# Kernel tuning notes

Measured on AMD Instinct MI355X. Metric: run time of the kernel, lower is better.

Reference implementation:

```python
"""Hybrid bidirectional encoder layer (Griffin-style gated parallel branches).

Per layer (adaLN conditioning from c on every sub-layer):
  1. macaron half-step SwiGLU FFN (pre-RMSNorm, residual weight 1/2)
  2. token mixing: one combined input projection, columns partitioned into
       [Fourier channel groups | MLA q-latent | MLA kv-latent | MLA rotary key | 2 branch gates]
     branch A: real part of 2-D DFT over (positions, group channels) per channel group, linear map to D_MODEL
     branch B: multi-head latent attention (low-rank q and kv, decoupled shared rotary key), bidirectional,
               swept over 128-query blocks, projected to D_MODEL
     merge: per-channel sigmoid gates (one per branch) from the normalised input, sum, one output projection
  3. macaron half-step SwiGLU FFN
Final RMSNorm.

Inputs: x (BATCH, SEQ, D_MODEL) f32, c (BATCH, D_MODEL) f32, positions (BATCH, SEQ) int32,
per-layer weights stacked on a leading DEPTH axis. Output: (BATCH, SEQ, D_MODEL).
"""
import jax, jax.numpy as jnp
from jax import lax

D_MODEL = 1024
BATCH = 4
SEQ = 8192
DEPTH = 1

FOURIER_GROUPS = 4
FOURIER_WIDTH = D_MODEL // 2
FOURIER_GROUP_DIM = FOURIER_WIDTH // FOURIER_GROUPS
MLA_HEADS = 8
QK_NOPE_DIM = 64
QK_ROPE_DIM = 32
V_HEAD_DIM = (D_MODEL // 2) // MLA_HEADS
Q_LORA_RANK = 384
KV_LORA_RANK = 256
Q_BLOCK = 128
ROPE_THETA = 10000.0
D_FF = 2816
NORM_EPS = 1e-6
N_ADA = 9
W_IN_COLS = FOURIER_WIDTH + Q_LORA_RANK + KV_LORA_RANK + QK_ROPE_DIM + 2 * D_MODEL
SPLIT_1 = FOURIER_WIDTH
SPLIT_2 = SPLIT_1 + Q_LORA_RANK
SPLIT_3 = SPLIT_2 + KV_LORA_RANK
SPLIT_4 = SPLIT_3 + QK_ROPE_DIM


def rms_norm(x, g):
    x32 = x.astype(jnp.float32)
    y = x32 * lax.rsqrt(jnp.mean(x32 * x32, axis=-1, keepdims=True) + NORM_EPS)
    return (y * g.astype(jnp.float32)).astype(x.dtype)


def modulate(h, shift, scale):
    return h * (1 + scale[:, None, :]) + shift[:, None, :]


def swiglu(h, w_gate, w_up, w_down):
    return (jax.nn.silu(h @ w_gate) * (h @ w_up)) @ w_down


def rope_tables(positions):
    half = QK_ROPE_DIM // 2
    inv_freq = 1.0 / (ROPE_THETA ** (jnp.arange(half, dtype=jnp.float32) * 2.0 / QK_ROPE_DIM))
    ang = positions.astype(jnp.float32)[..., None] * inv_freq
    return jnp.cos(ang), jnp.sin(ang)


def apply_rope(x, cos, sin):
    x32 = x.astype(jnp.float32)
    x1, x2 = jnp.split(x32, 2, axis=-1)
    out = jnp.concatenate([x1 * cos - x2 * sin, x2 * cos + x1 * sin], axis=-1)
    return out.astype(x.dtype)


def fourier_mix(u):
    b, s, _ = u.shape
    ug = u.reshape(b, s, FOURIER_GROUPS, FOURIER_GROUP_DIM).astype(jnp.float32)
    f = jnp.fft.fft2(ug, axes=(1, 3), norm="ortho").real
    return f.reshape(b, s, FOURIER_WIDTH).astype(u.dtype)


def mla_attention(q_lat, kv_lat, k_rope, positions, q_norm, w_q_up, kv_norm, w_kv_up):
    b, s, _ = q_lat.shape
    q = (rms_norm(q_lat, q_norm) @ w_q_up).reshape(b, s, MLA_HEADS, QK_NOPE_DIM + QK_ROPE_DIM)
    kv = (rms_norm(kv_lat, kv_norm) @ w_kv_up).reshape(b, s, MLA_HEADS, QK_NOPE_DIM + V_HEAD_DIM)
    q_nope, q_rot = q[..., :QK_NOPE_DIM], q[..., QK_NOPE_DIM:]
    k_nope, v = kv[..., :QK_NOPE_DIM], kv[..., QK_NOPE_DIM:]
    cos, sin = rope_tables(positions)
    q_rot = apply_rope(q_rot, cos[:, :, None, :], sin[:, :, None, :])
    k_rot = apply_rope(k_rope, cos, sin)
    sm_scale = (QK_NOPE_DIM + QK_ROPE_DIM) ** -0.5
    q_nope = q_nope * sm_scale
    q_rot = q_rot * sm_scale
    n_blk = s // Q_BLOCK
    qn_b = q_nope.reshape(b, n_blk, Q_BLOCK, MLA_HEADS, QK_NOPE_DIM).transpose(1, 0, 2, 3, 4)
    qr_b = q_rot.reshape(b, n_blk, Q_BLOCK, MLA_HEADS, QK_ROPE_DIM).transpose(1, 0, 2, 3, 4)

    def attend(blk):
        qn_i, qr_i = blk
        scores = (jnp.einsum('bqhd,bkhd->bhqk', qn_i, k_nope)
                  + jnp.einsum('bqhr,bkr->bhqk', qr_i, k_rot))
        p = jax.nn.softmax(scores.astype(jnp.float32), axis=-1).astype(v.dtype)
        return jnp.einsum('bhqk,bkhd->bqhd', p, v)

    o = lax.map(attend, (qn_b, qr_b))
    return o.transpose(1, 0, 2, 3, 4).reshape(b, s, MLA_HEADS * V_HEAD_DIM)


def setup_inputs(seed: int = 0) -> dict:
    key = jax.random.key(seed)
    ks = jax.random.split(key, 24)
    f32 = jnp.float32

    def w(k, shape, fan_in, gain=1.0):
        return (jax.random.normal(k, shape, f32) * (gain * fan_in ** -0.5)).astype(f32)

    def gain(k, shape):
        return 1.0 + 0.02 * jax.random.normal(k, shape, f32)

    L, D = DEPTH, D_MODEL
    x = jax.random.normal(ks[0], (BATCH, SEQ, D), f32)
    c = jax.random.normal(ks[1], (BATCH, D), f32)
    offs = jax.random.randint(ks[2], (BATCH, 1), 0, 1024, dtype=jnp.int32)
    positions = (offs + jnp.arange(SEQ, dtype=jnp.int32)[None, :]).astype(jnp.int32)
    return {
        "x": x,
        "c": c,
        "positions": positions,
        "ada_w": w(ks[3], (L, D, N_ADA * D), D, 0.2),
        "ada_b": 0.02 * jax.random.normal(ks[4], (L, N_ADA * D), f32),
        "ffn1_norm": gain(ks[5], (L, D)),
        "ffn1_w_gate": w(ks[6], (L, D, D_FF), D),
        "ffn1_w_up": w(ks[7], (L, D, D_FF), D),
        "ffn1_w_down": w(ks[8], (L, D_FF, D), D_FF),
        "mix_norm": gain(ks[9], (L, D)),
        "w_in": w(ks[10], (L, D, W_IN_COLS), D),
        "q_norm": gain(ks[11], (L, Q_LORA_RANK)),
        "w_q_up": w(ks[12], (L, Q_LORA_RANK, MLA_HEADS * (QK_NOPE_DIM + QK_ROPE_DIM)), Q_LORA_RANK),
        "kv_norm": gain(ks[13], (L, KV_LORA_RANK)),
        "w_kv_up": w(ks[14], (L, KV_LORA_RANK, MLA_HEADS * (QK_NOPE_DIM + V_HEAD_DIM)), KV_LORA_RANK),
        "w_fourier_out": w(ks[15], (L, FOURIER_WIDTH, D), FOURIER_WIDTH),
        "w_mla_out": w(ks[16], (L, MLA_HEADS * V_HEAD_DIM, D), MLA_HEADS * V_HEAD_DIM),
        "w_out": w(ks[17], (L, D, D), D),
        "ffn2_norm": gain(ks[18], (L, D)),
        "ffn2_w_gate": w(ks[19], (L, D, D_FF), D),
        "ffn2_w_up": w(ks[20], (L, D, D_FF), D),
        "ffn2_w_down": w(ks[21], (L, D_FF, D), D_FF),
        "final_norm": gain(ks[22], (D,)),
    }


def reference(x, c, positions, ada_w, ada_b, ffn1_norm, ffn1_w_gate, ffn1_w_up, ffn1_w_down,
              mix_norm, w_in, q_norm, w_q_up, kv_norm, w_kv_up, w_fourier_out, w_mla_out, w_out,
              ffn2_norm, ffn2_w_gate, ffn2_w_up, ffn2_w_down, final_norm):
    c_act = jax.nn.silu(c)
    for l in range(DEPTH):
        mod = c_act @ ada_w[l] + ada_b[l]
        (sh1, sc1, g1, sh2, sc2, g2, sh3, sc3, g3) = jnp.split(mod, N_ADA, axis=-1)

        h = modulate(rms_norm(x, ffn1_norm[l]), sh1, sc1)
        x = x + 0.5 * g1[:, None, :] * swiglu(h, ffn1_w_gate[l], ffn1_w_up[l], ffn1_w_down[l])

        h = modulate(rms_norm(x, mix_norm[l]), sh2, sc2)
        z = h @ w_in[l]
        u_f, q_lat, kv_lat, k_rope, gate_logits = jnp.split(
            z, [SPLIT_1, SPLIT_2, SPLIT_3, SPLIT_4], axis=-1)
        y_a = fourier_mix(u_f) @ w_fourier_out[l]
        y_b = mla_attention(q_lat, kv_lat, k_rope, positions, q_norm[l], w_q_up[l],
                            kv_norm[l], w_kv_up[l]) @ w_mla_out[l]
        gate_a, gate_b = jnp.split(jax.nn.sigmoid(gate_logits), 2, axis=-1)
        y = (gate_a * y_a + gate_b * y_b) @ w_out[l]
        x = x + g2[:, None, :] * y

        h = modulate(rms_norm(x, ffn2_norm[l]), sh3, sc3)
        x = x + 0.5 * g3[:, None, :] * swiglu(h, ffn2_w_gate[l], ffn2_w_up[l], ffn2_w_down[l])
    return rms_norm(x, final_norm)
```

## Files before the change

### kernel.hip

```cpp
#include <hip/hip_runtime.h>
#include <cstdio>
#include <cstdint>

#define LAS __attribute__((address_space(3)))
#define GAS __attribute__((address_space(1)))
typedef unsigned short bf16_t;
typedef short bf16x8 __attribute__((ext_vector_type(8)));
typedef short s16x4 __attribute__((ext_vector_type(4)));
typedef float f32x4 __attribute__((ext_vector_type(4)));
typedef float f32x2 __attribute__((ext_vector_type(2)));
typedef float f32x16 __attribute__((ext_vector_type(16)));
typedef unsigned u32x4 __attribute__((ext_vector_type(4)));
typedef unsigned u32x2 __attribute__((ext_vector_type(2)));

#ifndef MK_SINGLE
#define MK_SINGLE 1
#endif

constexpr int BATCH = 4, SEQ = 8192, DM = 1024, MTOK = BATCH * SEQ, DFF = 2816, NADA = 9 * DM;
constexpr int NWIN = 3840;
constexpr int QLR = 384, KVLR = 256, NQ = 768, NKV = 1024, ZLW = 768;
constexpr float NORM_EPS = 1e-6f;
constexpr float SCQ = 0.10206207261596575f * 1.4426950408889634f;

// ... 236 lines not shown
            for (int m = 0; m < 4; ++m) { const int row = row0 + ai * HALF + m * 16; const f32x4 a = acc[ai][bj][m][0], b = acc[ai][bj][m][1];
              const f32x4 cs = *(const f32x4*)(rope + (size_t)row * 32 + 4 * fq), sn = *(const f32x4*)(rope + (size_t)row * 32 + 16 + 4 * fq);
              f32x4 oa, ob;
              oa[0] = a[0] * cs[0] - a[1] * sn[0]; oa[1] = a[1] * cs[0] + a[0] * sn[0]; oa[2] = a[2] * cs[1] - a[3] * sn[1]; oa[3] = a[3] * cs[1] + a[2] * sn[1];
              ob[0] = b[0] * cs[2] - b[1] * sn[2]; ob[1] = b[1] * cs[2] + b[0] * sn[2]; ob[2] = b[2] * cs[3] - b[3] * sn[3]; ob[3] = b[3] * cs[3] + b[2] * sn[3];
              *(u32x4*)(KR + (size_t)row * 32 + 8 * fq) = pack8(oa, ob); }
        }
      }
    }
  }
};
struct EpiQ { static constexpr bool PERM = true; bf16_t* Q; const float* rsq; const float* rope;
  __device__ __forceinline__ void operator()(const Acc& acc, const Unit& u, int wr, int wc, int fr, int fq) const {
    const int row0 = u.pm * BM + wr * 64 + fr;
#pragma unroll
    for (int ai = 0; ai < 2; ++ai)
#pragma unroll
      for (int m = 0; m < 4; ++m) { const unsigned row = (unsigned)(row0 + ai * HALF + m * 16); const float rs = rsqrtf(rsq[row] * (1.0f / QLR) + NORM_EPS);
#pragma unroll
        for (int bj = 0; bj < 2; ++bj) { const unsigned c0 = (unsigned)(u.pn * BM + bj * HALF + wc * 32 + 8 * fq), d = c0 % 96u;
          f32x4 a = acc[ai][bj][m][0] * rs, b = acc[ai][bj][m][1] * rs;
          if (d >= 64u) { const unsigned j0 = (d - 64u) >> 1; const f32x4 cs = *(const f32x4*)(rope + (row * 32u + j0)), sn = *(const f32x4*)(rope + (row * 32u + 16u + j0));
            f32x4 oa, ob;
            oa[0] = a[0] * cs[0] - a[1] * sn[0]; oa[1] = a[1] * cs[0] + a[0] * sn[0]; oa[2] = a[2] * cs[1] - a[3] * sn[1]; oa[3] = a[3] * cs[1] + a[2] * sn[1];
            ob[0] = b[0] * cs[2] - b[1] * sn[2]; ob[1] = b[1] * cs[2] + b[0] * sn[2]; ob[2] = b[2] * cs[3] - b[3] * sn[3]; ob[3] = b[3] * cs[3] + b[2] * sn[3];
            a = oa; b = ob; }
          *(u32x4*)(Q + (row * (unsigned)NQ + c0)) = pack8(a, b);
          asm volatile("" ::: "memory"); } }
  }
};
struct EpiKV { static constexpr bool PERM = true; bf16_t* KV; const float* rsq;
  __device__ __forceinline__ void operator()(const Acc& acc, const Unit& u, int wr, int wc, int fr, int fq) const {
    const int row0 = u.pm * BM + wr * 64 + fr;
#pragma unroll
    for (int ai = 0; ai < 2; ++ai)
#pragma unroll
      for (int m = 0; m < 4; ++m) { const int row = row0 + ai * HALF + m * 16; const float rs = rsqrtf(rsq[row] * (1.0f / KVLR) + NORM_EPS);
#pragma unroll
        for (int bj = 0; bj < 2; ++bj) { const int c0 = u.pn * BM + bj * HALF + wc * 32 + 8 * fq;
          *(u32x4*)(KV + (size_t)row * NKV + c0) = pack8(acc[ai][bj][m][0] * rs, acc[ai][bj][m][1] * rs); } }
  }
};
template <bool ADD, int GOFF> struct EpiMerge { static constexpr bool PERM = true; bf16_t* YM; const bf16_t* G;
  __device__ __forceinline__ void operator()(const Acc& acc, const Unit& u, int wr, int wc, int fr, int fq) const {
    const int row0 = u.pm * BM + wr * 64 + fr;
#pragma unroll
    for (int ai = 0; ai < 2; ++ai)
#pragma unroll
      for (int m = 0; m < 4; ++m) { const int row = row0 + ai * HALF + m * 16;
#pragma unroll
        for (int bj = 0; bj < 2; ++bj) { const int c0 = u.pn * BM + bj * HALF + wc * 32 + 8 * fq;
          const u32x4 gw = *(const u32x4*)(G + (size_t)row * 2048 + GOFF + c0);
          f32x4 a = acc[ai][bj][m][0], b = acc[ai][bj][m][1];
#ifndef DBG_NOGATE
          a[0] *= bf_lo(gw.x); a[1] *= bf_hi(gw.x); a[2] *= bf_lo(gw.y); a[3] *= bf_hi(gw.y); b[0] *= bf_lo(gw.z); b[1] *= bf_hi(gw.z); b[2] *= bf_lo(gw.w); b[3] *= bf_hi(gw.w);
#else
          a[0] += 1e-30f * bf_lo(gw.x);
#endif
          bf16_t* p = YM + (size_t)row * DM + c0;
          if (ADD) { const u32x4 t = *(const u32x4*)p;
            a[0] += bf_lo(t.x); a[1] += bf_hi(t.x); a[2] += bf_lo(t.y); a[3] += bf_hi(t.y); b[0] += bf_lo(t.z); b[1] += bf_hi(t.z); b[2] += bf_lo(t.w); b[3] += bf_hi(t.w); }
          *(u32x4*)p = pack8(a, b); } }
  }
};
}

namespace attn {
constexpr int SHM_V = 64 * 64 * 2, SHM_K = 64 * 256, LDS_BYTES = 2 * SHM_V + 2 * SHM_K + 8 * 64 * 4;
constexpr float THRL = 11.5f;
#define KSWZ(row, colB) ((row) * 256 + ((colB) ^ (((row) & 7) << 4)))
__device__ __forceinline__ int crow(int r, int hi) { return (r & 3) + 8 * (r >> 2) + 4 * hi; }
typedef short v4i16_t __attribute__((ext_vector_type(4)));
__device__ __forceinline__ s16x4 vtr(const LAS unsigned char* p) { return __builtin_bit_cast(s16x4, __builtin_amdgcn_ds_read_tr16_b64_v4i16((LAS v4i16_t*)p)); }
__device__ __forceinline__ int swap23(int k) { return (k & ~0xC) | ((k & 4) << 1) | ((k & 8) >> 1); }
__device__ __forceinline__ int v_rd_base(int lane) { return ((lane & 3) << 3) | (((lane >> 2) & 3) << 6) | (((lane >> 4) & 1) << 5) | (((lane >> 5) & 1) << 8); }
template <int NB> __device__ __forceinline__ int t_st(int k, int n) { const int kk = swap23(k); return ((kk >> 3) * NB + (n >> 5)) * 512 + ((kk & 7) * 32 + (n & 31)) * 2; }
template <int NB> __device__ __forceinline__ bf16x8 t_frag(const LAS unsigned char* base, int ks, int nb) {
  const s16x4 l = vtr(base + nb * 512 + ks * (1024 * NB)), h = vtr(base + nb * 512 + ks * (1024 * NB) + 512 * NB);
  return (bf16x8){l[0], l[1], l[2], l[3], h[0], h[1], h[2], h[3]};
}
template <int NB> __device__ __forceinline__ int t_stn(int k, int n) { return ((k >> 3) * NB + (n >> 5)) * 512 + ((k & 7) * 32 + (n & 31)) * 2; }
template <bool FIRST> __device__ __forceinline__ float partialSM(f32x16& p0, f32x16& p1, float& mhat, f32x16& negm) {
  float a = fmaxf(fmaxf(p0[0], p0[1]), p0[2]), b = fmaxf(fmaxf(p1[0], p1[1]), p1[2]);
#pragma unroll
  for (int r = 3; r < 15; r += 2) { a = fmaxf(fmaxf(a, p0[r]), p0[r + 1]); b = fmaxf(fmaxf(b, p1[r]), p1[r + 1]); }
  float pmax = fmaxf(fmaxf(a, b), fmaxf(p0[15], p1[15]));
  { auto rr = __builtin_amdgcn_permlane32_swap(__float_as_uint(pmax), __float_as_uint(pmax), false, false);
    pmax = fmaxf(__uint_as_float(rr[0]), __uint_as_float(rr[1])); }
  float alpha = 1.f;
  if (FIRST || !__builtin_expect(__all(pmax <= THRL), 1)) {
    const float dl = FIRST ? pmax : fmaxf(pmax, 0.f);
    mhat += dl;
#pragma unroll
    for (int r = 0; r < 16; ++r) { p0[r] -= dl; p1[r] -= dl; negm[r] = -mhat; }
    if (!FIRST) alpha = __builtin_amdgcn_exp2f(-dl);
  }
#pragma unroll
  for (int r = 0; r < 16; ++r) p0[r] = __builtin_amdgcn_exp2f(p0[r]);
  return alpha;
}
__device__ __forceinline__ void finishSM(f32x16& p0, f32x16& p1, bf16x8& pa0, bf16x8& pa1, bf16x8& pa2, bf16x8& pa3) {
#pragma unroll
  for (int r = 0; r < 16; ++r) p1[r] = __builtin_amdgcn_exp2f(p1[r]);
#define PK8(P, BASE, OUT) do { u32x4 w = {cvt_pk_bf16(P[BASE + 0], P[BASE + 1]), cvt_pk_bf16(P[BASE + 2], P[BASE + 3]), cvt_pk_bf16(P[BASE + 4], P[BASE + 5]), cvt_pk_bf16(P[BASE + 6], P[BASE + 7])}; \
    OUT = __builtin_bit_cast(bf16x8, w); } while (0)
  PK8(p0, 0, pa0); PK8(p0, 8, pa1); PK8(p1, 0, pa2); PK8(p1, 8, pa3);
#undef PK8
}
__device__ __forceinline__ void qkt(f32x16& p0, f32x16& p1, const LAS unsigned char* Ks, const bf16x8* qr, const f32x16& negm, int r32, int hi) {
#pragma unroll
  for (int d0 = 0; d0 < 6; ++d0) { const int cb = (d0 * 16 + hi * 8) * 2;
    const bf16x8 b0 = *(const LAS bf16x8*)(Ks + KSWZ(r32, cb));
    const bf16x8 b1 = *(const LAS bf16x8*)(Ks + KSWZ(32 + r32, cb));
    if (d0 == 0) { p0 = __builtin_amdgcn_mfma_f32_32x32x16_bf16(b0, qr[0], negm, 0, 0, 0); p1 = __builtin_amdgcn_mfma_f32_32x32x16_bf16(b1, qr[0], negm, 0, 0, 0); }
    else { p0 = __builtin_amdgcn_mfma_f32_32x32x16_bf16(b0, qr[d0], p0, 0, 0, 0); p1 = __builtin_amdgcn_mfma_f32_32x32x16_bf16(b1, qr[d0], p1, 0, 0, 0); } }
}
__device__ __forceinline__ void pv2(f32x16* o, f32x16& ol, const LAS unsigned char* vb, bf16x8 pa0, bf16x8 pa1, bf16x8 pa2, bf16x8 pa3) {
  const bf16x8 ones = {0x3F80, 0x3F80, 0x3F80, 0x3F80, 0x3F80, 0x3F80, 0x3F80, 0x3F80};
#pragma unroll
  for (int d0 = 0; d0 < 2; ++d0) {
    const bf16x8 v0 = t_frag<2>(vb, 0, d0), v1 = t_frag<2>(vb, 1, d0), v2 = t_frag<2>(vb, 2, d0), v3 = t_frag<2>(vb, 3, d0);
    o[d0] = __builtin_amdgcn_mfma_f32_32x32x16_bf16(pa0, v0, o[d0], 0, 0, 0);
    o[d0] = __builtin_amdgcn_mfma_f32_32x32x16_bf16(pa1, v1, o[d0], 0, 0, 0);
    o[d0] = __builtin_amdgcn_mfma_f32_32x32x16_bf16(pa2, v2, o[d0], 0, 0, 0);
    o[d0] = __builtin_amdgcn_mfma_f32_32x32x16_bf16(pa3, v3, o[d0], 0, 0, 0);
  }
  ol = __builtin_amdgcn_mfma_f32_32x32x16_bf16(pa0, ones, ol, 0, 0, 0);
  ol = __builtin_amdgcn_mfma_f32_32x32x16_bf16(pa1, ones, ol, 0, 0, 0);
  ol = __builtin_amdgcn_mfma_f32_32x32x16_bf16(pa2, ones, ol, 0, 0, 0);
  ol = __builtin_amdgcn_mfma_f32_32x32x16_bf16(pa3, ones, ol, 0, 0, 0);
}
__device__ __forceinline__ unsigned f2bf(float f) { unsigned u = __float_as_uint(f); return (u + 0x7fffu + ((u >> 16) & 1u)) >> 16; }

__device__ __forceinline__ void attn_unit(int b, int h, int qb, const bf16_t* Q, const bf16_t* KV, const bf16_t* KR, bf16_t* O, LAS unsigned char* lds, const int wid) {
  const int lane = fresh_lane(), tid = wid * 64 + lane, r32 = lane & 31, hi = lane >> 5;
  LAS unsigned char* V_lds = lds; LAS unsigned char* K_lds = lds + 2 * SHM_V;
  LAS float* ws = (LAS float*)(lds + 2 * SHM_V + 2 * SHM_K) + wid * 64; LAS float* li_l = ws; LAS float* al_l = ws + 32;
  float mhat = 0.f; f32x16 o[2] = {}; f32x16 ol = {}; f32x16 negm = {}; bf16x8 qr[6];
  const size_t tok0 = (size_t)b * SEQ;
  const bf16_t* Qw = Q + (tok0 + qb * 256 + wid * 32 + r32) * NQ + h * 96 + hi * 8;
#pragma unroll
  for (int d0 = 0; d0 < 6; ++d0) qr[d0] = *(const bf16x8*)(Qw + d0 * 16);
  const int srow = tid >> 3, sch = tid & 7;
  const bf16_t* kp = KV + (tok0 + srow) * NKV + h * 128 + sch * 8; const bf16_t* vp = kp + 64; const bf16_t* rp = KR + (tok0 + srow) * 32 + sch * 4;
  const int kst = KSWZ(srow, sch * 16), vst = t_stn<2>(srow, sch * 8), rst = KSWZ(srow, 128 + (sch >> 1) * 16) + (sch & 1) * 8;
  const LAS unsigned char* vb0 = V_lds + v_rd_base(lane);
  bf16x8 ksA, vsA, ksB, vsB; u32x2 rsA, rsB;
#define SLOAD(S, k0) do { ks##S = *(const bf16x8*)(kp + (size_t)(k0) * NKV); vs##S = *(const bf16x8*)(vp + (size_t)(k0) * NKV); rs##S = *(const u32x2*)(rp + (size_t)(k0) * 32); } while (0)
#define SWRITE(bf, S) do { *(LAS bf16x8*)(K_lds + (bf) * SHM_K + kst) = ks##S; *(LAS bf16x8*)(V_lds + (bf) * SHM_V + vst) = vs##S; *(LAS u32x2*)(K_lds + (bf) * SHM_K + rst) = rs##S; } while (0)
#define SWAIT() asm volatile("s_waitcnt vmcnt(3)" ::: "memory")
#define RESC(a) do { if (__any((a) != 1.f)) { if (hi == 0) al_l[r32] = (a); LDS_WAIT(); \
    _Pragma("unroll") for (int r = 0; r < 16; ++r) { const float f_ = al_l[crow(r, hi)]; o[0][r] *= f_; o[1][r] *= f_; ol[r] *= f_; } } } while (0)
#define SBAR() __builtin_amdgcn_sched_barrier(0)
  f32x16 pA0, pA1, pB0, pB1; float alA, alB; bf16x8 pa0, pa1, pa2, pa3; constexpr int NT = SEQ / 64;
  SLOAD(A, 0); VM_WAIT(); SWRITE(0, A); __syncthreads();
  qkt(pA0, pA1, K_lds, qr, negm, r32, hi); alA = partialSM<true>(pA0, pA1, mhat, negm);
  SLOAD(B, 64); SLOAD(A, 128);
  SWAIT(); SWRITE(1, B); __syncthreads();
  for (int j = 1; j + 1 < NT; j += 2) {
    SBAR(); qkt(pB0, pB1, K_lds + SHM_K, qr, negm, r32, hi);
    finishSM(pA0, pA1, pa0, pa1, pa2, pa3); SBAR();
    SLOAD(B, (j + 2) * 64); SBAR();
    pv2(o, ol, vb0, pa0, pa1, pa2, pa3); alB = partialSM<false>(pB0, pB1, mhat, negm);
    __syncthreads(); SWAIT(); SWRITE(0, A);
    RESC(alB); __syncthreads();
    SBAR(); qkt(pA0, pA1, K_lds, qr, negm, r32, hi);
    finishSM(pB0, pB1, pa0, pa1, pa2, pa3); SBAR();
    if (j + 3 < NT) SLOAD(A, (j + 3) * 64); SBAR();
    pv2(o, ol, vb0 + SHM_V, pa0, pa1, pa2, pa3); alA = partialSM<false>(pA0, pA1, mhat, negm);
    __syncthreads(); SWAIT(); SWRITE(1, B);
    RESC(alA); __syncthreads();
  }
  SBAR(); qkt(pB0, pB1, K_lds + SHM_K, qr, negm, r32, hi);
  finishSM(pA0, pA1, pa0, pa1, pa2, pa3); SBAR();
  pv2(o, ol, vb0, pa0, pa1, pa2, pa3); alB = partialSM<false>(pB0, pB1, mhat, negm);
  __syncthreads(); RESC(alB);
  finishSM(pB0, pB1, pa0, pa1, pa2, pa3); SBAR();
  pv2(o, ol, vb0 + SHM_V, pa0, pa1, pa2, pa3);
  float rli[16];
#pragma unroll
  for (int r = 0; r < 16; ++r) rli[r] = __builtin_amdgcn_rcpf(ol[r]);
  bf16_t* Ow = O + (tok0 + qb * 256 + wid * 32) * 512 + h * 64;
#pragma unroll
  for (int r = 0; r < 16; ++r) { const int orow = crow(r, hi);
#pragma unroll
    for (int d0 = 0; d0 < 2; ++d0) Ow[(size_t)orow * 512 + d0 * 32 + r32] = (bf16_t)f2bf(o[d0][r] * rli[r]); }
  VM_WAIT(); __syncthreads();
#undef SLOAD
#undef SWRITE
#undef SWAIT
#undef RESC
#undef SBAR
}
}

namespace fft {
using attn::crow; using attn::t_st; using attn::t_frag; using attn::v_rd_base; using attn::f2bf;
__device__ __forceinline__ int am64(int row, int k) { return row * 128 + ((((k >> 3) ^ (row & 7))) << 4) + (k & 7) * 2; }
__device__ __forceinline__ int am128(int row, int k) { return row * 256 + ((((k >> 3) ^ (row & 15))) << 4) + (k & 7) * 2; }
constexpr int T_OFF = 0, A_OFF = 65536, TWL_OFF = 65536 + 24576;
__device__ __forceinline__ void stage1(const bf16_t* V, bf16_t* Y, const bf16_t* c64  , const float* tw, LAS unsigned char* lds, int first, int stride, const int wid) {
  const int lane = fresh_lane(), tid = wid * 64 + lane, r32 = lane & 31, hi = lane >> 5;
  LAS unsigned char* T = lds + T_OFF; LAS unsigned char* A = lds + A_OFF; LAS f32x2* twl = (LAS f32x2*)(lds + TWL_OFF);
#pragma unroll
  for (int i = 0; i < 3; ++i) { const int idx = tid + 512 * i, mi = idx >> 9, ch = idx & 511, row = ch >> 3, kc = ch & 7;
    *(LAS u32x4*)(A + mi * 8192 + am64(row, kc * 8)) = *(const u32x4*)(c64 + mi * 4096 + row * 64 + kc * 8); }
  u32x4 st[8];
#define F1_LOAD(u) do { const int b_ = (u) >> 8, b2_ = ((u) >> 1) & 127, hf_ = (u) & 1; \
    _Pragma("unroll") for (int i = 0; i < 8; ++i) { const int idx = tid + 512 * i, a = idx >> 6, n = (idx & 63) * 8; const int gcol = (n < 256) ? hf_ * 256 + n : 512 + hf_ * 256 + (n - 256); \
      st[i] = *(const u32x4*)(V + ((size_t)b_ * SEQ + 128 * a + b2_) * 1024 + gcol); } } while (0)
  int u = first; if (u >= 1024) return;
  F1_LOAD(u);
  for (;;) {
    const int b = u >> 8, b2 = (u >> 1) & 127, hf = u & 1;
#pragma unroll
    for (int i = 0; i < 8; ++i) { const int idx = tid + 512 * i, a = idx >> 6, n = (idx & 63) * 8; *(LAS u32x4*)(T + t_st<16>(a, n)) = st[i]; }
    if (tid < 64) twl[tid] = *(const f32x2*)(tw + ((size_t)tid * 128 + b2) * 2);
    __syncthreads();
    const int un = u + stride; if (un < 1024) F1_LOAD(un);
    const LAS unsigned char* tb = T + v_rd_base(lane);
    {
      asm volatile("" ::: "memory");
      const int nbr = wid, nbi = 8 + wid;
      f32x16 ar[2] = {}, ai[2] = {};
#pragma unroll
      for (int ks = 0; ks < 4; ++ks) {
        const bf16x8 Br = t_frag<16>(tb, ks, nbr), Bi = t_frag<16>(tb, ks, nbi);
#pragma unroll
        for (int mb = 0; mb < 2; ++mb) { const int off = am64(32 * mb + r32, 16 * ks + 8 * hi);
          const bf16x8 Ac = *(const LAS bf16x8*)(A + off), As = *(const LAS bf16x8*)(A + 8192 + off), An = *(const LAS bf16x8*)(A + 16384 + off);
          ar[mb] = __builtin_amdgcn_mfma_f32_32x32x16_bf16(Ac, Br, ar[mb], 0, 0, 0); ar[mb] = __builtin_amdgcn_mfma_f32_32x32x16_bf16(As, Bi, ar[mb], 0, 0, 0);
          ai[mb] = __builtin_amdgcn_mfma_f32_32x32x16_bf16(Ac, Bi, ai[mb], 0, 0, 0); ai[mb] = __builtin_amdgcn_mfma_f32_32x32x16_bf16(An, Br, ai[mb], 0, 0, 0); }
      }
      const int colr = hf * 256 + 32 * wid + r32;
#pragma unroll
      for (int mb = 0; mb < 2; ++mb)
#pragma unroll
        for (int r = 0; r < 16; ++r) { const int c = 32 * mb + crow(r, hi); const f32x2 t = twl[c]; const float yr = ar[mb][r], yi = ai[mb][r];
          bf16_t* dst = Y + (((size_t)b * 64 + c) * 128 + b2) * 1024 + colr;
          dst[0] = (bf16_t)f2bf(yr * t.x + yi * t.y); dst[512] = (bf16_t)f2bf(yi * t.x - yr * t.y); }
    }
    __syncthreads();
    if (un >= 1024) break; u = un;
  }
#undef F1_LOAD
}
__device__ __forceinline__ void stage2(const bf16_t* Y, bf16_t* F, const bf16_t* c128  , LAS unsigned char* lds, int first, int stride, const int wid) {
  const int lane = fresh_lane(), tid = wid * 64 + lane, r32 = lane & 31, hi = lane >> 5;
  LAS unsigned char* T = lds + T_OFF; LAS unsigned char* A = lds + A_OFF;
#pragma unroll
  for (int i = 0; i < 8; ++i) { const int idx = tid + 512 * i, mi = idx >> 11, ch = idx & 2047, row = ch >> 4, kc = ch & 15;
    *(LAS u32x4*)(A + mi * 32768 + am128(row, kc * 8)) = *(const u32x4*)(c128 + mi * 16384 + row * 128 + kc * 8); }
  u32x4 st[8];
#define F2_LOAD(u) do { const int b_ = (u) >> 8, c_ = ((u) >> 2) & 63, qt_ = (u) & 3; \
    _Pragma("unroll") for (int i = 0; i < 8; ++i) { const int idx = tid + 512 * i, row = idx >> 5, n = (idx & 31) * 8; const int gcol = (n < 128) ? qt_ * 128 + n : 512 + qt_ * 128 + (n - 128); \
      st[i] = *(const u32x4*)(Y + (((size_t)b_ * 64 + c_) * 128 + row) * 1024 + gcol); } } while (0)
  int u = first; if (u >= 1024) return;
  F2_LOAD(u);
  for (;;) {
    const int b = u >> 8, c = (u >> 2) & 63, qt = u & 3;
#pragma unroll
    for (int i = 0; i < 8; ++i) { const int idx = tid + 512 * i, row = idx >> 5, n = (idx & 31) * 8; *(LAS u32x4*)(T + t_st<8>(row, n)) = st[i]; }
    __syncthreads();
    const int un = u + stride; if (un < 1024) F2_LOAD(un);
    const LAS unsigned char* tb = T + v_rd_base(lane);
    const int nb = wid & 3, mh = wid >> 2;
    asm volatile("" ::: "memory");
    f32x16 acc[2] = {};
#pragma unroll
    for (int ks = 0; ks < 8; ++ks) {
      const bf16x8 Br = t_frag<8>(tb, ks, nb), Bi = t_frag<8>(tb, ks, 4 + nb);
#pragma unroll
      for (int mb = 0; mb < 2; ++mb) { const int off = am128(64 * mh + 32 * mb + r32, 16 * ks + 8 * hi);
        const bf16x8 Ac = *(const LAS bf16x8*)(A + off), As = *(const LAS bf16x8*)(A + 32768 + off);
        acc[mb] = __builtin_amdgcn_mfma_f32_32x32x16_bf16(Ac, Br, acc[mb], 0, 0, 0); acc[mb] = __builtin_amdgcn_mfma_f32_32x32x16_bf16(As, Bi, acc[mb], 0, 0, 0); }
    }
#pragma unroll
    for (int mb = 0; mb < 2; ++mb)
#pragma unroll
      for (int r = 0; r < 16; ++r) { const int d = 64 * mh + 32 * mb + crow(r, hi);
        F[((size_t)b * SEQ + c + 64 * d) * 512 + qt * 128 + 32 * nb + r32] = (bf16_t)f2bf(acc[mb][r]); }
    __syncthreads();
    if (un >= 1024) break; u = un;
  }
#undef F2_LOAD
}
}

#define XB_TMO      128
#define XB_XCNT(j)  (256  + 64 * (j))
#define XB_XSUB(j)  (1280 + 64 * (j))
#define XB_XGEN(j)  (2304 + 64 * (j))
#define XB_TOP      3328
#define XB_TOPGEN   3392
#define XCD_BAR_WORDS 3456
#define XB_SPIN_CAP (1u << 18)
__device__ __forceinline__ unsigned xb_ld(unsigned* p)              { return __hip_atomic_load(p, __ATOMIC_RELAXED, __HIP_MEMORY_SCOPE_AGENT); }
__device__ __forceinline__ unsigned xb_add(unsigned* p, unsigned v) { return __hip_atomic_fetch_add(p, v, __ATOMIC_RELAXED, __HIP_MEMORY_SCOPE_AGENT); }
__device__ __forceinline__ unsigned xb_xcc_id() { return (unsigned)__builtin_amdgcn_s_getreg((3 << 11) | 20) & 0xFu; }
#define XB_SPIN(cond, bar) do { unsigned _sp = 0; while (cond) { __builtin_amdgcn_s_sleep(1); \
    if ((++_sp & 255u) == 0u) { if (xb_ld(&(bar)[XB_TMO])) break; if (_sp > XB_SPIN_CAP) { atomicAdd(&(bar)[XB_TMO], 1u); break; } } } } while (0)
struct XcdBarrier { unsigned* bar; unsigned x; volatile LAS unsigned* st; };
__device__ __forceinline__ XcdBarrier xcd_barrier_post(unsigned* bar, volatile LAS unsigned* st) {
  XcdBarrier b; b.bar = bar; b.x = xb_xcc_id(); b.st = st;
  if (threadIdx.x == 0) (void)xb_add(&bar[XB_XCNT(b.x)], 1u);
  return b;
}
__device__ __forceinline__ void xcd_barrier_complete(unsigned* bar, unsigned x, unsigned& nloc, unsigned& nx) {
  const unsigned G = gridDim.x * gridDim.y * gridDim.z;
  unsigned sum, cnt, mine, sp = 0u;
  for (;;) {
    sum = 0u; cnt = 0u; mine = 0u;
#pragma unroll
    for (unsigned j = 0; j < 16; ++j) { const unsigned c = xb_ld(&bar[XB_XCNT(j)]); sum += c; cnt += (c > 0u) ? 1u : 0u; mine = (j == x) ? c : mine; }
    if (sum == G) break;
    __builtin_amdgcn_s_sleep(1);
    if ((++sp & 255u) == 0u) { if (xb_ld(&bar[XB_TMO])) break; if (sp > XB_SPIN_CAP) { atomicAdd(&bar[XB_TMO], 1u); break; } }
  }
  nloc = mine > 0u ? mine : 1u; nx = cnt > 0u ? cnt : 1u;
}
__device__ __forceinline__ void xcd_barrier(const XcdBarrier& b) {
  asm volatile("s_waitcnt vmcnt(0)" ::: "memory");
  __syncthreads();
  if (threadIdx.x == 0) {
    unsigned* bar = b.bar;
    __builtin_amdgcn_s_waitcnt(0);
    unsigned nloc = b.st[0], nx = b.st[1];
    if (nloc == 0u) { xcd_barrier_complete(bar, b.x, nloc, nx); b.st[0] = nloc; b.st[1] = nx; }
    const unsigned old = xb_add(&bar[XB_XSUB(b.x)], 1u);
    const unsigned gen = old / nloc;
    if (old + 1u == (gen + 1u) * nloc) {
// ... 262 lines not shown
```

Measured before the change: 2.582 ms.

## Interleave QK^T, PV MFMAs and exp2 in hand-scheduled attention phases

Replaces the qkt/finishSM/pv2/partialSM helper calls in the MLA attention main loop with explicitly interleaved macros. PHASE_A overlaps the QK^T MFMAs for the current tile with V fragment loads and bf16 packing of the previous tile's probabilities. PHASE_B overlaps the PV and row-sum MFMAs with the exp2 of the current scores, and DECIDE uses a lazy-rescale threshold to compute the max update. The goal is to hide VALU exp and LDS latency behind matrix ops. The cost is more register pressure and heavily hand-pinned scheduling that may not suit the compiler's allocation.

```diff
diff --git a/kernel.hip b/kernel.hip
--- a/kernel.hip
+++ b/kernel.hip
@@ -412,31 +412,89 @@
 #define RESC(a) do { if (__any((a) != 1.f)) { if (hi == 0) al_l[r32] = (a); LDS_WAIT(); \
     _Pragma("unroll") for (int r = 0; r < 16; ++r) { const float f_ = al_l[crow(r, hi)]; o[0][r] *= f_; o[1][r] *= f_; ol[r] *= f_; } } } while (0)
 #define SBAR() __builtin_amdgcn_sched_barrier(0)
-  f32x16 pA0, pA1, pB0, pB1; float alA, alB; bf16x8 pa0, pa1, pa2, pa3; constexpr int NT = SEQ / 64;
+  f32x16 pA0, pA1, pB0, pB1; float alpha; constexpr int NT = SEQ / 64;
+  int ka[4];
+#pragma unroll
+  for (int j = 0; j < 4; ++j) ka[j] = KSWZ(r32, j * 32 + hi * 16);
+  const bf16x8 ones = {0x3F80, 0x3F80, 0x3F80, 0x3F80, 0x3F80, 0x3F80, 0x3F80, 0x3F80};
+  bf16x8 kfA0, kfA1, kfB0, kfB1, kfC0, kfC1, vf0, vf1, vf2, vf3, wf0, wf1, wf2, wf3; u32x4 pw0, pw1, pw2, pw3;
+#define KRD(S, d0, KB) do { kf##S##0 = *(const LAS bf16x8*)((KB) + ka[(d0) & 3] + ((d0) >> 2) * 128); kf##S##1 = *(const LAS bf16x8*)((KB) + ka[(d0) & 3] + ((d0) >> 2) * 128 + 8192); } while (0)
+#define MF(A, B, C) __builtin_amdgcn_mfma_f32_32x32x16_bf16(A, B, C, 0, 0, 0)
+#define PKW(P, B) (u32x4){cvt_pk_bf16(P[B], P[B + 1]), cvt_pk_bf16(P[B + 2], P[B + 3]), cvt_pk_bf16(P[B + 4], P[B + 5]), cvt_pk_bf16(P[B + 6], P[B + 7])}
+#define PAF(k) __builtin_bit_cast(bf16x8, pw##k)
+#define PIN(x) asm volatile("" : "+v"(x))
+#define EX3(X, B) do { X[B] = __builtin_amdgcn_exp2f(X[B]); X[B + 1] = __builtin_amdgcn_exp2f(X[B + 1]); X[B + 2] = __builtin_amdgcn_exp2f(X[B + 2]); PIN(X); } while (0)
+#define EX2(X, B) do { X[B] = __builtin_amdgcn_exp2f(X[B]); X[B + 1] = __builtin_amdgcn_exp2f(X[B + 1]); PIN(X); } while (0)
+#define PHASE_A(C0, C1, P0, P1, KB, VB, PREV) do { \
+    KRD(A, 0, KB); KRD(B, 1, KB); SBAR(); \
+    C0 = MF(kfA0, qr[0], negm); if (PREV) vf0 = t_frag<2>(VB, 0, 0); SBAR(); \
+    C1 = MF(kfA1, qr[0], negm); KRD(C, 2, KB); SBAR(); \
+    C0 = MF(kfB0, qr[1], C0); if (PREV) vf1 = t_frag<2>(VB, 1, 0); SBAR(); \
+    C1 = MF(kfB1, qr[1], C1); KRD(A, 3, KB); SBAR(); \
+    C0 = MF(kfC0, qr[2], C0); if (PREV) { vf2 = t_frag<2>(VB, 2, 0); pw0 = PKW(P0, 0); PIN(pw0); } SBAR(); \
+    C1 = MF(kfC1, qr[2], C1); KRD(B, 4, KB); SBAR(); \
+    C0 = MF(kfA0, qr[3], C0); if (PREV) { vf3 = t_frag<2>(VB, 3, 0); pw1 = PKW(P0, 8); PIN(pw1); } SBAR(); \
+    C1 = MF(kfA1, qr[3], C1); KRD(C, 5, KB); SBAR(); \
+    C0 = MF(kfB0, qr[4], C0); if (PREV) { pw2 = PKW(P1, 0); PIN(pw2); } SBAR(); \
+    C1 = MF(kfB1, qr[4], C1); SBAR(); \
+    C0 = MF(kfC0, qr[5], C0); if (PREV) { pw3 = PKW(P1, 8); PIN(pw3); } SBAR(); \
+    C1 = MF(kfC1, qr[5], C1); SBAR(); } while (0)
+#define DECIDE(C0, C1, FIRST) do { \
+    float a_ = fmaxf(fmaxf(C0[0], C0[1]), C0[2]), b_ = fmaxf(fmaxf(C1[0], C1[1]), C1[2]); \
+    _Pragma("unroll") for (int r = 3; r < 15; r += 2) { a_ = fmaxf(fmaxf(a_, C0[r]), C0[r + 1]); b_ = fmaxf(fmaxf(b_, C1[r]), C1[r + 1]); } \
+    float pmax = fmaxf(fmaxf(a_, b_), fmaxf(C0[15], C1[15])); \
+    { auto rr = __builtin_amdgcn_permlane32_swap(__float_as_uint(pmax), __float_as_uint(pmax), false, false); pmax = fmaxf(__uint_as_float(rr[0]), __uint_as_float(rr[1])); } \
+    alpha = 1.f; \
+    if ((FIRST) || !__builtin_expect(__all(pmax <= THRL), 1)) { const float dl = (FIRST) ? pmax : fmaxf(pmax, 0.f); mhat += dl; \
+      _Pragma("unroll") for (int r = 0; r < 16; ++r) { C0[r] -= dl; C1[r] -= dl; negm[r] = -mhat; } \
+      if (!(FIRST)) alpha = __builtin_amdgcn_exp2f(-dl); } SBAR(); } while (0)
+#define PHASE_B(C0, C1, VB) do { \
+    o[0] = MF(PAF(0), vf0, o[0]); EX3(C0, 0); wf0 = t_frag<2>(VB, 0, 1); SBAR(); \
+    o[0] = MF(PAF(1), vf1, o[0]); EX3(C0, 3); wf1 = t_frag<2>(VB, 1, 1); SBAR(); \
+    o[0] = MF(PAF(2), vf2, o[0]); EX3(C0, 6); wf2 = t_frag<2>(VB, 2, 1); SBAR(); \
+    o[0] = MF(PAF(3), vf3, o[0]); EX3(C0, 9); wf3 = t_frag<2>(VB, 3, 1); SBAR(); \
+    ol = MF(PAF(0), ones, ol); EX3(C0, 12); SBAR(); \
+    ol = MF(PAF(1), ones, ol); C0[15] = __builtin_amdgcn_exp2f(C0[15]); PIN(C0); EX2(C1, 0); SBAR(); \
+    ol = MF(PAF(2), ones, ol); EX3(C1, 2); SBAR(); \
+    ol = MF(PAF(3), ones, ol); EX3(C1, 5); SBAR(); \
+    o[1] = MF(PAF(0), wf0, o[1]); EX2(C1, 8); SBAR(); \
+    o[1] = MF(PAF(1), wf1, o[1]); EX2(C1, 10); SBAR(); \
+    o[1] = MF(PAF(2), wf2, o[1]); EX2(C1, 12); SBAR(); \
+    o[1] = MF(PAF(3), wf3, o[1]); EX2(C1, 14); SBAR(); } while (0)
+#define EXALL(C0, C1) do { _Pragma("unroll") for (int r = 0; r < 16; ++r) { C0[r] = __builtin_amdgcn_exp2f(C0[r]); C1[r] = __builtin_amdgcn_exp2f(C1[r]); } } while (0)
+  const LAS unsigned char* Kb0 = K_lds; const LAS unsigned char* Kb1 = K_lds + SHM_K; const LAS unsigned char* Vb0 = vb0; const LAS unsigned char* Vb1 = vb0 + SHM_V;
   SLOAD(A, 0); VM_WAIT(); SWRITE(0, A); __syncthreads();
-  qkt(pA0, pA1, K_lds, qr, negm, r32, hi); alA = partialSM<true>(pA0, pA1, mhat, negm);
+  PHASE_A(pA0, pA1, pA0, pA1, Kb0, Vb0, false); DECIDE(pA0, pA1, true); EXALL(pA0, pA1);
   SLOAD(B, 64); SLOAD(A, 128);
   SWAIT(); SWRITE(1, B); __syncthreads();
   for (int j = 1; j + 1 < NT; j += 2) {
-    SBAR(); qkt(pB0, pB1, K_lds + SHM_K, qr, negm, r32, hi);
-    finishSM(pA0, pA1, pa0, pa1, pa2, pa3); SBAR();
+    SBAR(); PHASE_A(pB0, pB1, pA0, pA1, Kb1, Vb0, true);
     SLOAD(B, (j + 2) * 64); SBAR();
-    pv2(o, ol, vb0, pa0, pa1, pa2, pa3); alB = partialSM<false>(pB0, pB1, mhat, negm);
+    DECIDE(pB0, pB1, false); PHASE_B(pB0, pB1, Vb0);
     __syncthreads(); SWAIT(); SWRITE(0, A);
-    RESC(alB); __syncthreads();
-    SBAR(); qkt(pA0, pA1, K_lds, qr, negm, r32, hi);
-    finishSM(pB0, pB1, pa0, pa1, pa2, pa3); SBAR();
+    RESC(alpha); __syncthreads();
+    SBAR(); PHASE_A(pA0, pA1, pB0, pB1, Kb0, Vb1, true);
     if (j + 3 < NT) SLOAD(A, (j + 3) * 64); SBAR();
-    pv2(o, ol, vb0 + SHM_V, pa0, pa1, pa2, pa3); alA = partialSM<false>(pA0, pA1, mhat, negm);
+    DECIDE(pA0, pA1, false); PHASE_B(pA0, pA1, Vb1);
     __syncthreads(); SWAIT(); SWRITE(1, B);
-    RESC(alA); __syncthreads();
-  }
-  SBAR(); qkt(pB0, pB1, K_lds + SHM_K, qr, negm, r32, hi);
-  finishSM(pA0, pA1, pa0, pa1, pa2, pa3); SBAR();
-  pv2(o, ol, vb0, pa0, pa1, pa2, pa3); alB = partialSM<false>(pB0, pB1, mhat, negm);
-  __syncthreads(); RESC(alB);
-  finishSM(pB0, pB1, pa0, pa1, pa2, pa3); SBAR();
-  pv2(o, ol, vb0 + SHM_V, pa0, pa1, pa2, pa3);
+    RESC(alpha); __syncthreads();
+  }
+  SBAR(); PHASE_A(pB0, pB1, pA0, pA1, Kb1, Vb0, true);
+  DECIDE(pB0, pB1, false); PHASE_B(pB0, pB1, Vb0);
+  RESC(alpha);
+  pw0 = PKW(pB0, 0); pw1 = PKW(pB0, 8); pw2 = PKW(pB1, 0); pw3 = PKW(pB1, 8);
+  pv2(o, ol, Vb1, PAF(0), PAF(1), PAF(2), PAF(3));
+#undef KRD
+#undef MF
+#undef PKW
+#undef PAF
+#undef EX3
+#undef PIN
+#undef EX2
+#undef PHASE_A
+#undef DECIDE
+#undef PHASE_B
+#undef EXALL
   float rli[16];
 #pragma unroll
   for (int r = 0; r < 16; ++r) rli[r] = __builtin_amdgcn_rcpf(ol[r]);
```

Result: no change. 2.566 ms (-0.6%).
